# Optimization experiments

Measured on AMD Instinct MI355X. Metric: run time of the kernel, lower is better.

## Reference

```python
"""Hybrid parallel-head-group backbone for a diffusion / flow-matching generator over latent tokens.

Inputs:  x (BATCH, SEQ, D_MODEL) noisy latent tokens on a GRID_W-wide grid, c (BATCH, D_MODEL) conditioning,
         ctx (BATCH, CTX_LEN, D_MODEL) context tokens (un-noised prefix), c_ctx (D_MODEL,) learned context modulation vector,
         plus stacked per-layer weights.
Output:  (BATCH, SEQ, D_MODEL) final-RMSNormed latent stream after DEPTH layers.
Each layer: adaLN-modulated RMSNorm -> single combined input projection -> four parallel head groups
(short gated conv | 2-D Fourier | windowed GQA with sink + context keys | chunked spatial-gating MLP)
-> concat -> output projection -> gated residual; then adaLN-modulated RMSNorm -> SwiGLU -> gated residual.
"""
import jax, jax.numpy as jnp
from jax import lax

D_MODEL = 2048
BATCH = 16
SEQ = 2048
DEPTH = 4

GRID_W = 64
CTX_LEN = 256
EPS = 1e-6
NEG = -1e30

MIX_WIDTH = D_MODEL
CONV_WIDTH = MIX_WIDTH // 4
FOURIER_WIDTH = MIX_WIDTH // 4
FOURIER_GROUPS = 4
HEAD_DIM = 64
ATTN_WIDTH = MIX_WIDTH // 4
ATTN_HEADS = ATTN_WIDTH // HEAD_DIM
ATTN_KV_HEADS = ATTN_HEADS // 4
KV_WIDTH = ATTN_KV_HEADS * HEAD_DIM
WINDOW = 128
BLOCK = 128
SCALE = HEAD_DIM ** -0.5
ROPE_THETA = 10000.0
MLP_WIDTH = MIX_WIDTH // 4
MLP_GROUPS = 4
CHUNK = 128
D_FF = -(-8 * D_MODEL // (3 * 256)) * 256

OFF_AX = 0
OFF_AB = OFF_AX + CONV_WIDTH
OFF_AC = OFF_AB + CONV_WIDTH
OFF_F = OFF_AC + CONV_WIDTH
OFF_Q = OFF_F + FOURIER_WIDTH
OFF_K = OFF_Q + ATTN_WIDTH
OFF_V = OFF_K + KV_WIDTH
OFF_U = OFF_V + KV_WIDTH
OFF_MV = OFF_U + MLP_WIDTH
N_PROJ = OFF_MV + MLP_WIDTH


def rmsnorm(x, g):
    xf = x.astype(jnp.float32)
    y = xf * lax.rsqrt(jnp.mean(xf * xf, axis=-1, keepdims=True) + EPS)
    return (y * g.astype(jnp.float32)).astype(x.dtype)


def short_conv(xt, gb, gc, w_conv):
    z = gc * xt
    zp = jnp.pad(z, ((0, 0), (1, 1), (0, 0)))
    y = zp[:, :-2] * w_conv[0] + zp[:, 1:-1] * w_conv[1] + zp[:, 2:] * w_conv[2]
    return gb * y


def fourier_mix(z):
    b, n_pos, _ = z.shape
    zg = z.reshape(b, n_pos, FOURIER_GROUPS, FOURIER_WIDTH // FOURIER_GROUPS).astype(jnp.float32)
    f = jnp.fft.fftn(zg, axes=(1, 3), norm='ortho')
    return jnp.real(f).astype(z.dtype).reshape(b, n_pos, FOURIER_WIDTH)


def axial_rope(t, row, col):
    half = HEAD_DIM // 2
    quarter = half // 2
    inv = ROPE_THETA ** (-jnp.arange(quarter, dtype=jnp.float32) / quarter)

    def rot(ta, pos):
        ang = pos.astype(jnp.float32)[:, None] * inv[None, :]
        cs = jnp.cos(ang)[None, :, None, :].astype(t.dtype)
        sn = jnp.sin(ang)[None, :, None, :].astype(t.dtype)
        t1, t2 = ta[..., :quarter], ta[..., quarter:]
        return jnp.concatenate([t1 * cs - t2 * sn, t2 * cs + t1 * sn], axis=-1)

    return jnp.concatenate([rot(t[..., :half], row), rot(t[..., half:], col)], axis=-1)


def latent_attention(q, k, v, kc, vc, sink):
    b, n_pos = q.shape[0], q.shape[1]
    n_blk = n_pos // BLOCK
    lc = kc.shape[1]
    grp = ATTN_HEADS // ATTN_KV_HEADS
    qb = q.reshape(b, n_blk, BLOCK, ATTN_KV_HEADS, grp, HEAD_DIM)

    def band(t):
        tp = jnp.pad(t, ((0, 0), (BLOCK, BLOCK), (0, 0), (0, 0)))
        tp = tp.reshape(b, n_blk + 2, BLOCK, ATTN_KV_HEADS, HEAD_DIM)
        return jnp.concatenate([tp[:, :-2], tp[:, 1:-1], tp[:, 2:]], axis=2)

    kb, vb = band(k), band(v)
    s_loc = jnp.einsum('bnqkgd,bnjkd->bnkgqj', qb, kb).astype(jnp.float32) * SCALE
    s_ctx = jnp.einsum('bnqkgd,bckd->bnkgqc', qb, kc).astype(jnp.float32) * SCALE
    blk = jnp.arange(n_blk)[:, None, None]
    qpos = blk * BLOCK + jnp.arange(BLOCK)[None, :, None]
    kpos = (blk - 1) * BLOCK + jnp.arange(3 * BLOCK)[None, None, :]
    valid = (jnp.abs(qpos - kpos) <= WINDOW) & (kpos >= 0) & (kpos < n_pos)
    s_loc = jnp.where(valid[None, :, None, None], s_loc, NEG)
    sk = jnp.broadcast_to(sink.astype(jnp.float32).reshape(ATTN_KV_HEADS, grp)[None, None, :, :, None, None],
                          s_loc.shape[:-1] + (1,))
    probs = jax.nn.softmax(jnp.concatenate([s_loc, s_ctx, sk], axis=-1), axis=-1).astype(v.dtype)
    o = (jnp.einsum('bnkgqj,bnjkd->bnqkgd', probs[..., :3 * BLOCK], vb)
         + jnp.einsum('bnkgqc,bckd->bnqkgd', probs[..., 3 * BLOCK:3 * BLOCK + lc], vc))
    return o.reshape(b, n_pos, ATTN_WIDTH)


def context_attention(qc, kc, vc, sink):
    b, lc = qc.shape[0], qc.shape[1]
    grp = ATTN_HEADS // ATTN_KV_HEADS
    qg = qc.reshape(b, lc, ATTN_KV_HEADS, grp, HEAD_DIM)
    s = jnp.einsum('bqkgd,bckd->bkgqc', qg, kc).astype(jnp.float32) * SCALE
    sk = jnp.broadcast_to(sink.astype(jnp.float32).reshape(ATTN_KV_HEADS, grp)[None, :, :, None, None],
                          s.shape[:-1] + (1,))
    probs = jax.nn.softmax(jnp.concatenate([s, sk], axis=-1), axis=-1).astype(vc.dtype)
    o = jnp.einsum('bkgqc,bckd->bqkgd', probs[..., :lc], vc)
    return o.reshape(b, lc, ATTN_WIDTH)


def chunk_mlp(u, v, w_s, b_s):
    b, n_pos, _ = u.shape
    n_chunk = n_pos // CHUNK
    cg = MLP_WIDTH // MLP_GROUPS
    vf = v.reshape(b, n_chunk, CHUNK, MLP_GROUPS, cg).astype(jnp.float32)
    mu = jnp.mean(vf, axis=-1, keepdims=True)
    var = jnp.mean(jnp.square(vf - mu), axis=-1, keepdims=True)
    vn = ((vf - mu) * lax.rsqrt(var + EPS)).astype(v.dtype)
    mixed = jnp.einsum('gpq,bnqgc->bnpgc', w_s, vn) + b_s.T[None, None, :, :, None]
    return (u.reshape(b, n_chunk, CHUNK, MLP_GROUPS, cg) * mixed).reshape(b, n_pos, MLP_WIDTH)


def split_kv(pkv):
    b, n_pos = pkv.shape[0], pkv.shape[1]
    k = pkv[..., :KV_WIDTH].reshape(b, n_pos, ATTN_KV_HEADS, HEAD_DIM)
    v = pkv[..., KV_WIDTH:].reshape(b, n_pos, ATTN_KV_HEADS, HEAD_DIM)
    return k, v


def token_mixers(p, kc, vc, w_conv, w_s, b_s, sink, pos):
    b, n_pos = p.shape[0], p.shape[1]
    ya = short_conv(p[..., OFF_AX:OFF_AB], p[..., OFF_AB:OFF_AC], p[..., OFF_AC:OFF_F], w_conv)
    yb = fourier_mix(p[..., OFF_F:OFF_Q])
    q = p[..., OFF_Q:OFF_K].reshape(b, n_pos, ATTN_HEADS, HEAD_DIM)
    if pos is None:
        yc = context_attention(q, kc, vc, sink)
    else:
        row, col = pos
        k, v = split_kv(p[..., OFF_K:OFF_U])
        yc = latent_attention(axial_rope(q, row, col), axial_rope(k, row, col), v, kc, vc, sink)
    yd = chunk_mlp(jax.nn.gelu(p[..., OFF_U:OFF_MV]), jax.nn.gelu(p[..., OFF_MV:N_PROJ]), w_s, b_s)
    return jnp.concatenate([ya, yb, yc, yd], axis=-1)


def swiglu(h, w_gate, w_up, w_down):
    return (jax.nn.silu(h @ w_gate) * (h @ w_up)) @ w_down


def setup_inputs(seed: int = 0) -> dict:
    key = jax.random.key(seed)
    ks = jax.random.split(key, 18)
    f32 = jnp.float32
    nrm = lambda k, shape, s: jax.random.normal(k, shape, f32) * s
    return {
        'x': nrm(ks[0], (BATCH, SEQ, D_MODEL), 1.0),
        'c': nrm(ks[1], (BATCH, D_MODEL), 1.0),
        'ctx': nrm(ks[2], (BATCH, CTX_LEN, D_MODEL), 1.0),
        'c_ctx': nrm(ks[3], (D_MODEL,), 1.0),
        'w_ada': nrm(ks[4], (DEPTH, D_MODEL, 6 * D_MODEL), 0.5 * D_MODEL ** -0.5),
        'b_ada': nrm(ks[5], (DEPTH, 6 * D_MODEL), 0.02),
        'g_norm1': 1.0 + nrm(ks[6], (DEPTH, D_MODEL), 0.02),
        'w_in': nrm(ks[7], (DEPTH, D_MODEL, N_PROJ), D_MODEL ** -0.5),
        'w_conv': nrm(ks[8], (DEPTH, 3, CONV_WIDTH), 3 ** -0.5),
        'sink': nrm(ks[9], (DEPTH, ATTN_HEADS), 0.5),
        'w_s': nrm(ks[10], (DEPTH, MLP_GROUPS, CHUNK, CHUNK), CHUNK ** -0.5),
        'b_s': 1.0 + nrm(ks[11], (DEPTH, MLP_GROUPS, CHUNK), 0.1),
        'w_out': nrm(ks[12], (DEPTH, MIX_WIDTH, D_MODEL), MIX_WIDTH ** -0.5),
        'g_norm2': 1.0 + nrm(ks[13], (DEPTH, D_MODEL), 0.02),
        'w_gate': nrm(ks[14], (DEPTH, D_MODEL, D_FF), D_MODEL ** -0.5),
        'w_up': nrm(ks[15], (DEPTH, D_MODEL, D_FF), D_MODEL ** -0.5),
        'w_down': nrm(ks[16], (DEPTH, D_FF, D_MODEL), D_FF ** -0.5),
        'g_final': 1.0 + nrm(ks[17], (D_MODEL,), 0.02),
    }


def reference(x, c, ctx, c_ctx, w_ada, b_ada, g_norm1, w_in, w_conv, sink, w_s, b_s, w_out, g_norm2,
              w_gate, w_up, w_down, g_final):
    n_pos = x.shape[1]
    ROWS = n_pos // GRID_W
    row = jnp.repeat(jnp.arange(ROWS, dtype=jnp.int32), GRID_W)
    col = jnp.tile(jnp.arange(GRID_W, dtype=jnp.int32), ROWS)
    silu_c = jax.nn.silu(c)
    silu_cc = jax.nn.silu(c_ctx)
    xc = ctx
    for l in range(DEPTH):
        last = l == DEPTH - 1
        mod = (silu_c @ w_ada[l] + b_ada[l])[:, None, :]
        mod_c = silu_cc @ w_ada[l] + b_ada[l]
        sh1, sc1, gt1, sh2, sc2, gt2 = jnp.split(mod, 6, axis=-1)
        csh1, csc1, cgt1, csh2, csc2, cgt2 = jnp.split(mod_c, 6, axis=-1)
        h = rmsnorm(x, g_norm1[l]) * (1 + sc1) + sh1
        hc = rmsnorm(xc, g_norm1[l]) * (1 + csc1) + csh1
        if last:
            kc, vc = split_kv(hc @ w_in[l][:, OFF_K:OFF_U])
        else:
            pc = hc @ w_in[l]
            kc, vc = split_kv(pc[..., OFF_K:OFF_U])
            yc_ctx = token_mixers(pc, kc, vc, w_conv[l], w_s[l], b_s[l], sink[l], None)
            xc_new = xc + cgt1 * (yc_ctx @ w_out[l])
            hc2 = rmsnorm(xc_new, g_norm2[l]) * (1 + csc2) + csh2
            xc_next = xc_new + cgt2 * swiglu(hc2, w_gate[l], w_up[l], w_down[l])
        p = h @ w_in[l]
        y = token_mixers(p, kc, vc, w_conv[l], w_s[l], b_s[l], sink[l], (row, col))
        x = x + gt1 * (y @ w_out[l])
        h2 = rmsnorm(x, g_norm2[l]) * (1 + sc2) + sh2
        x = x + gt2 * swiglu(h2, w_gate[l], w_up[l], w_down[l])
        if not last:
            xc = xc_next
    return rmsnorm(x, g_final)
```

## Files before the change

### kernel.hip

```cpp
#include <hip/hip_runtime.h>
#include <cstdio>
#include <cstdint>
namespace pg8 {
#define PG8_LAS __attribute__((address_space(3)))
typedef unsigned short bf16_t;
typedef short bf16x8 __attribute__((ext_vector_type(8)));
typedef float f32x4 __attribute__((ext_vector_type(4)));
typedef unsigned u32x4 __attribute__((ext_vector_type(4)));
constexpr int BM = 256, BK = 64, HALF = 128, HTB = HALF * BK * 2  , STAGE_BYTES = 8 * HTB, NXCD = 8, WGM = 8;

__host__ __device__ __forceinline__ int lds_byte(int r, int c) { const int st = (r >> 4) * 2 + (c >> 5), rr = r & 15, cc = c & 31, ob = rr * 64 + cc * 2; return st * 1024 + (ob ^ (((ob >> 9) & 1) << 5)); }
__host__ __device__ __forceinline__ void stage_rc(int b, int& R, int& C) { const int st = b / 1024, sb = b % 1024, swz = sb ^ (((sb >> 9) & 1) << 5); R = (st >> 1) * 16 + swz / 64; C = (st & 1) * 32 + (swz % 64) / 2; }
__host__ __device__ __forceinline__ int perm32(int rho) { const int n = rho >> 4, i = rho & 15; return 8 * (i >> 2) + 4 * n + (i & 3); }

struct Unit { int pm, pn; };
struct Gemm { const bf16_t* A; const bf16_t* Bt; int M, N, K, lda, ldb; };

struct StaticOrder {
    int nM, nN, nwg, G, c;
    __host__ __device__ void init(int M, int N, int G_, int c_) { nM = M / BM; nN = N / BM; nwg = nM * nN; G = G_; c = c_; }
    __host__ __device__ bool next(int i, Unit& u) const {
        const long L = (long)i * G + c; if (L >= nwg) return false;
        int wgid = (int)L; { const int q = nwg / NXCD, r = nwg % NXCD, xcd = wgid % NXCD, off = wgid / NXCD; wgid = (xcd < r ? xcd * (q + 1) : r * (q + 1) + (xcd - r) * q) + off; }
        const int nig = WGM * nN, gid = wgid / nig, fm = gid * WGM, gsz = (nM - fm) < WGM ? (nM - fm) : WGM;
        u.pm = fm + ((wgid % nig) % gsz); u.pn = (wgid % nig) / gsz; return true;
    }
    __device__ __forceinline__ void a_ready(const Unit&) const {}
    __device__ __forceinline__ void done(const Unit&) const {}
};

struct OrderIn : StaticOrder {
    int extra;
    __host__ __device__ bool next(int i, Unit& u) const {
        const long L = (long)i * G + c; if (L < nwg) return StaticOrder::next(i, u);
        const long j = L - nwg; if (j >= extra) return false;
        u.pm = 128 + (int)j; u.pn = 10; return true;
    }
};
__device__ __forceinline__ unsigned cvt_pk_bf16(float lo, float hi) { unsigned r; asm volatile("v_cvt_pk_bf16_f32 %0, %1, %2" : "=v"(r) : "v"(lo), "v"(hi)); return r; }
typedef float f32x2 __attribute__((ext_vector_type(2)));
__device__ __forceinline__ float silu_f(float x) { return x * __builtin_amdgcn_rcpf(1.0f + __expf(-x)); }
struct EpiP {
    static constexpr bool PERM = true, AFTER_DRAIN = false;
    bf16_t* O; int ldc;
    __device__ __forceinline__ void operator()(const f32x4 (&acc)[2][2][4][2], const Unit& u, int wr, int wc, int fr, int fq) const {
        const int row0 = u.pm * BM + wr * 64 + fr, col0 = u.pn * BM + wc * 32 + 8 * fq;
#pragma unroll
        for (int ai = 0; ai < 2; ++ai)
#pragma unroll
            for (int m = 0; m < 4; ++m) { bf16_t* rowp = O + (size_t)(row0 + ai * HALF + m * 16) * ldc + col0;
#pragma unroll
                for (int bj = 0; bj < 2; ++bj) { const f32x4 v0 = acc[ai][bj][m][0], v1 = acc[ai][bj][m][1];
                    u32x4 w; w.x = cvt_pk_bf16(v0[0], v0[1]); w.y = cvt_pk_bf16(v0[2], v0[3]); w.z = cvt_pk_bf16(v1[0], v1[1]); w.w = cvt_pk_bf16(v1[2], v1[3]);
                    *(u32x4*)(rowp + bj * HALF) = w; } }
    }
};
struct EpiDelta {
    static constexpr bool PERM = true, AFTER_DRAIN = false;
    bf16_t* O; const float* modl; int goff;
    __device__ __forceinline__ void operator()(const f32x4 (&acc)[2][2][4][2], const Unit& u, int wr, int wc, int fr, int fq) const {
        const int b = u.pm < 128 ? (u.pm >> 3) : 16;
        const float* gate = modl + (size_t)b * 12288 + goff;
        const int row0 = u.pm * BM + wr * 64 + fr, col0 = u.pn * BM + wc * 32 + 8 * fq;
        f32x4 gv[2][2];
#pragma unroll
        for (int bj = 0; bj < 2; ++bj)
#pragma unroll
            for (int n = 0; n < 2; ++n) gv[bj][n] = *(const f32x4*)(gate + col0 + bj * HALF + 4 * n);
#pragma unroll
        for (int ai = 0; ai < 2; ++ai)
#pragma unroll
            for (int m = 0; m < 4; ++m) { bf16_t* rowp = O + (size_t)(row0 + ai * HALF + m * 16) * 2048 + col0;
#pragma unroll
                for (int bj = 0; bj < 2; ++bj) { const f32x4 v0 = acc[ai][bj][m][0] * gv[bj][0], v1 = acc[ai][bj][m][1] * gv[bj][1];
                    u32x4 w; w.x = cvt_pk_bf16(v0[0], v0[1]); w.y = cvt_pk_bf16(v0[2], v0[3]); w.z = cvt_pk_bf16(v1[0], v1[1]); w.w = cvt_pk_bf16(v1[2], v1[3]);
                    *(u32x4*)(rowp + bj * HALF) = w; } }
    }
};
struct EpiGU {
    static constexpr bool PERM = true, AFTER_DRAIN = false;
    bf16_t* O;
    __device__ __forceinline__ void operator()(const f32x4 (&acc)[2][2][4][2], const Unit& u, int wr, int wc, int fr, int fq) const {
        const int row0 = u.pm * BM + wr * 64 + fr, col0 = u.pn * HALF + wc * 32 + 8 * fq;
#pragma unroll
        for (int ai = 0; ai < 2; ++ai)
#pragma unroll
            for (int m = 0; m < 4; ++m) { bf16_t* rowp = O + (size_t)(row0 + ai * HALF + m * 16) * 5632 + col0;
                const f32x4 g0 = acc[ai][0][m][0], g1 = acc[ai][0][m][1], u0 = acc[ai][1][m][0], u1 = acc[ai][1][m][1];
                u32x4 w;
                w.x = cvt_pk_bf16(silu_f(g0[0]) * u0[0], silu_f(g0[1]) * u0[1]); w.y = cvt_pk_bf16(silu_f(g0[2]) * u0[2], silu_f(g0[3]) * u0[3]);
                w.z = cvt_pk_bf16(silu_f(g1[0]) * u1[0], silu_f(g1[1]) * u1[1]); w.w = cvt_pk_bf16(silu_f(g1[2]) * u1[2], silu_f(g1[3]) * u1[3]);
                *(u32x4*)rowp = w; }
    }
// ... 145 lines not shown
#undef PG8_LDB
#undef PG8_MMA
#undef PG8_WAIT_V
#undef PG8_WAIT_L
#undef PG8_BAR
#undef PG8_SCHED
}
}
#define GAS __attribute__((address_space(1)))
#define LAS __attribute__((address_space(3)))
typedef unsigned short bf16_t;
typedef unsigned u32x4 __attribute__((ext_vector_type(4)));
typedef unsigned u32x2 __attribute__((ext_vector_type(2)));
typedef float f32x4 __attribute__((ext_vector_type(4)));
typedef float f32x2 __attribute__((ext_vector_type(2)));

constexpr int D = 2048, NBATCH = 16, SEQ = 2048, DEPTH = 4, CTXL = 256;
constexpr int ML = NBATCH * SEQ, MC = NBATCH * CTXL, MT = ML + MC;
constexpr int NPROJ = 3840, DFF = 5632, NGU = 2 * DFF, MODW = 6 * D;
constexpr int OFF_AX = 0, OFF_AB = 512, OFF_AC = 1024, OFF_F = 1536, OFF_Q = 2048, OFF_K = 2560, OFF_V = 2688, OFF_U = 2816, OFF_MV = 3328;
constexpr float EPS = 1e-6f;
constexpr int NWAVES = 8, NTHREADS = 512;

constexpr size_t al256(size_t x) { return (x + 255) & ~(size_t)255; }
constexpr size_t WS_CTL = 0, CTL_ZERO_BYTES = 1u << 20;
constexpr size_t WS_WIN = CTL_ZERO_BYTES;
constexpr size_t WS_WOUT = WS_WIN + (size_t)DEPTH * NPROJ * D * 2;
constexpr size_t WS_WGU = WS_WOUT + (size_t)DEPTH * D * D * 2;
constexpr size_t WS_WDN = WS_WGU + (size_t)DEPTH * NGU * D * 2;
constexpr size_t WS_MOD = WS_WDN + (size_t)DEPTH * D * DFF * 2;
constexpr size_t WS_MODP = al256(WS_MOD + (size_t)DEPTH * 17 * MODW * 4);
constexpr size_t WS_XS = al256(WS_MODP + (size_t)DEPTH * 8 * 17 * MODW * 4);
constexpr size_t WS_H = WS_XS + (size_t)MT * D * 4;
constexpr size_t WS_P = WS_H + (size_t)MT * D * 2;
constexpr size_t WS_Y = WS_P + (size_t)MT * NPROJ * 2;
constexpr size_t WS_HF = WS_P;
constexpr size_t WS_TT = WS_Y + (size_t)MT * D * 2;
static_assert(WS_HF + (size_t)MT * DFF * 2 <= WS_TT, "hf overlay");
constexpr size_t WS_TTC = WS_TT + (size_t)NBATCH * 512 * 4096 * 2;
constexpr size_t WS_DFTN = WS_TTC + (size_t)NBATCH * 512 * 512 * 2;
constexpr size_t WS_DFTC = WS_DFTN + (size_t)2048 * 4096 * 2;
constexpr size_t WS_ROPE = WS_DFTC + (size_t)256 * 512 * 2;
constexpr size_t WS_CSBD = WS_ROPE + (size_t)2048 * 32 * 8;
constexpr size_t WS_DL = WS_CSBD + (size_t)1024 * 512 * 2;
constexpr size_t WS_END = WS_DL + (size_t)MT * D * 2;
constexpr int CW_BAR = 4096;

constexpr int LDS_BYTES = 147456;
constexpr int LDSCTL_OFF = 146432, MISC_OFF = LDSCTL_OFF;

#define LDS_WAIT() asm volatile("s_waitcnt lgkmcnt(0)" ::: "memory")
__device__ __forceinline__ float bf2f(unsigned b) { return __uint_as_float(b << 16); }
__device__ __forceinline__ unsigned f2bf(float f) { unsigned u = __float_as_uint(f); return (u + 0x7fffu + ((u >> 16) & 1u)) >> 16; }
__device__ __forceinline__ unsigned pk2(float lo, float hi) { return f2bf(lo) | (f2bf(hi) << 16); }
__device__ __forceinline__ void unpack8(const u32x4 w, float* o) {
    o[0] = __uint_as_float(w.x << 16); o[1] = __uint_as_float(w.x & 0xffff0000u); o[2] = __uint_as_float(w.y << 16); o[3] = __uint_as_float(w.y & 0xffff0000u);
    o[4] = __uint_as_float(w.z << 16); o[5] = __uint_as_float(w.z & 0xffff0000u); o[6] = __uint_as_float(w.w << 16); o[7] = __uint_as_float(w.w & 0xffff0000u);
}
__device__ __forceinline__ float wave_sum(float v) {
#pragma unroll
    for (int o = 1; o < 64; o <<= 1) v += __shfl_xor(v, o);
    return v;
}
__device__ __forceinline__ float gelu_tanh(float x) {
    const float u = 0.7978845608028654f * (x + 0.044715f * x * x * x);
    const float e = __expf(2.0f * u);
    const float t = 1.0f - 2.0f * __builtin_amdgcn_rcpf(1.0f + e);
    return 0.5f * x * (1.0f + t);
}
#define XB_TMO      128
#define XB_XCNT(j)  (256  + 64 * (j))
#define XB_XSUB(j)  (1280 + 64 * (j))
#define XB_XGEN(j)  (2304 + 64 * (j))
#define XB_TOP      3328
#define XB_TOPGEN   3392
#define XCD_BAR_WORDS 3456
#define XB_SPIN_CAP (1u << 18)

__device__ __forceinline__ unsigned xb_ld(unsigned* p)              { return __hip_atomic_load(p, __ATOMIC_RELAXED, __HIP_MEMORY_SCOPE_AGENT); }
__device__ __forceinline__ unsigned xb_add(unsigned* p, unsigned v) { return __hip_atomic_fetch_add(p, v, __ATOMIC_RELAXED, __HIP_MEMORY_SCOPE_AGENT); }
__device__ __forceinline__ unsigned xb_xcc_id() { return (unsigned)__builtin_amdgcn_s_getreg((3 << 11) | 20) & 0xFu; }
#define XB_SPIN(cond, bar) do { unsigned _sp = 0; while (cond) { __builtin_amdgcn_s_sleep(1); \
    if ((++_sp & 255u) == 0u) { if (xb_ld(&(bar)[XB_TMO])) break; if (_sp > XB_SPIN_CAP) { atomicAdd(&(bar)[XB_TMO], 1u); break; } } } } while (0)

struct XcdBarrier {
    unsigned* bar; unsigned x;
    volatile LAS unsigned* st;
};

__device__ __forceinline__ XcdBarrier xcd_barrier_post(unsigned* bar, volatile LAS unsigned* st) {
    XcdBarrier b; b.bar = bar; b.x = xb_xcc_id(); b.st = st;
    if (threadIdx.x == 0) (void)xb_add(&bar[XB_XCNT(b.x)], 1u);
    return b;
}
__device__ __forceinline__ void xcd_barrier_complete(unsigned* bar, unsigned x, unsigned& nloc, unsigned& nx) {
    const unsigned G = gridDim.x * gridDim.y * gridDim.z;
    unsigned sum, cnt, mine, sp = 0u;
    for (;;) {
        sum = 0u; cnt = 0u; mine = 0u;
#pragma unroll
        for (unsigned j = 0; j < 16; ++j) { const unsigned c = xb_ld(&bar[XB_XCNT(j)]); sum += c; cnt += (c > 0u) ? 1u : 0u; mine = (j == x) ? c : mine; }
        if (sum == G) break;
        __builtin_amdgcn_s_sleep(1);
        if ((++sp & 255u) == 0u) { if (xb_ld(&bar[XB_TMO])) break; if (sp > XB_SPIN_CAP) { atomicAdd(&bar[XB_TMO], 1u); break; } }
    }
    nloc = mine > 0u ? mine : 1u; nx = cnt > 0u ? cnt : 1u;
}
// ... 215 lines not shown
            else { const int which = fq >> 1, sub = fq & 1; float t1[8], t2[8];
                unpack8(*(const u32x4*)(qp + 32 * s + 8 * sub), t1); unpack8(*(const u32x4*)(qp + 32 * s + 16 + 8 * sub), t2);
                float o[8];
#pragma unroll
                for (int i = 0; i < 8; ++i) { const f32x2 cs = rope[qpos * 32 + s * 16 + sub * 8 + i]; o[i] = which == 0 ? (t1[i] * cs.x - t2[i] * cs.y) : (t2[i] * cs.x + t1[i] * cs.y); }
                u32x4 w; w.x = pk2(o[0], o[1]); w.y = pk2(o[2], o[3]); w.z = pk2(o[4], o[5]); w.w = pk2(o[6], o[7]);
                Qf[qblk][s] = __builtin_bit_cast(bf16x8_t, w); }
        }
    }
    f32x4 O[4][4]; float mrun[4], lsum[4];
    const float sk = sinkl[h] * L2E;
#pragma unroll
    for (int qblk = 0; qblk < 4; ++qblk) { mrun[qblk] = sk; lsum[qblk] = fq == 0 ? 1.0f : 0.0f;
#pragma unroll
        for (int db = 0; db < 4; ++db) O[qblk][db] = (f32x4){0.f, 0.f, 0.f, 0.f}; }
    const int ntiles = isctx ? 4 : 10;
#pragma unroll 1
    for (int t = 0; t < ntiles; ++t) {
        bool local; int k0;
        if (isctx) { local = false; k0 = t * 64; } else if (t < 6) { local = true; k0 = (qb - 1) * 128 + t * 64; } else { local = false; k0 = (t - 6) * 64; }
        if (local && (k0 < 0 || k0 >= 2048)) continue;
        __syncthreads();
        { const int j = tid >> 3, part = tid & 7, half = part >> 2, which = (part >> 1) & 1, sub = part & 1;
          const size_t rowk = local ? (size_t)b * 2048 + k0 + j : (size_t)ML + b * 256 + k0 + j;
          const bf16_t* kp = P + rowk * NPROJ + OFF_K + kvh * 64; const bf16_t* vp = P + rowk * NPROJ + OFF_V + kvh * 64 + part * 8;
          const u32x4 vraw = *(const u32x4*)vp;
          u32x4 kw;
          if (local) { float t1[8], t2[8], ko[8]; const int kpos = k0 + j;
              unpack8(*(const u32x4*)(kp + half * 32 + sub * 8), t1); unpack8(*(const u32x4*)(kp + half * 32 + 16 + sub * 8), t2);
#pragma unroll
              for (int i = 0; i < 8; ++i) { const f32x2 cs = rope[kpos * 32 + half * 16 + sub * 8 + i]; ko[i] = which == 0 ? (t1[i] * cs.x - t2[i] * cs.y) : (t2[i] * cs.x + t1[i] * cs.y); }
              kw.x = pk2(ko[0], ko[1]); kw.y = pk2(ko[2], ko[3]); kw.z = pk2(ko[4], ko[5]); kw.w = pk2(ko[6], ko[7]); }
          else kw = *(const u32x4*)(kp + part * 8);
          *(LAS u32x4*)(Ks + j * ATT_LD + part * 8) = kw;
          const unsigned vw[4] = {vraw.x, vraw.y, vraw.z, vraw.w};
#pragma unroll
          for (int i = 0; i < 4; ++i) { Vt[(part * 8 + 2 * i) * ATT_LD + j] = (bf16_t)(vw[i] & 0xffffu); Vt[(part * 8 + 2 * i + 1) * ATT_LD + j] = (bf16_t)(vw[i] >> 16); }
        }
        __syncthreads();
#pragma unroll 1
        for (int kb = 0; kb < 64; kb += 32) {
            const int kmin = k0 + kb;
            if (local && (kmin + 31 < p0 - 128 || kmin > p0 + 63 + 128)) continue;
            bf16x8_t Kf[2][2];
#pragma unroll
            for (int blk = 0; blk < 2; ++blk)
#pragma unroll
                for (int s = 0; s < 2; ++s) Kf[blk][s] = *(const LAS bf16x8_t*)(Ks + (kb + 16 * blk + fr) * ATT_LD + 32 * s + 8 * fq);
            bf16x8_t Vf[4];
#pragma unroll
            for (int db = 0; db < 4; ++db) { const LAS bf16_t* vp = Vt + (16 * db + fr) * ATT_LD + kb + 4 * fq;
                const bf16x4_t lo = *(const LAS bf16x4_t*)vp, hi = *(const LAS bf16x4_t*)(vp + 16);
                Vf[db] = __builtin_shufflevector(lo, hi, 0, 1, 2, 3, 4, 5, 6, 7); }
#pragma unroll
            for (int qblk = 0; qblk < 4; ++qblk) {
                f32x4 S0 = (f32x4){0.f, 0.f, 0.f, 0.f}, S1 = S0;
                S0 = __builtin_amdgcn_mfma_f32_16x16x32_bf16(Kf[0][0], Qf[qblk][0], S0, 0, 0, 0); S0 = __builtin_amdgcn_mfma_f32_16x16x32_bf16(Kf[0][1], Qf[qblk][1], S0, 0, 0, 0);
                S1 = __builtin_amdgcn_mfma_f32_16x16x32_bf16(Kf[1][0], Qf[qblk][0], S1, 0, 0, 0); S1 = __builtin_amdgcn_mfma_f32_16x16x32_bf16(Kf[1][1], Qf[qblk][1], S1, 0, 0, 0);
                float sv[8]; bool valid[8];
                const int qpos = p0 + qblk * 16 + fr;
#pragma unroll
                for (int r = 0; r < 4; ++r) { sv[r] = S0[r] * QS; sv[4 + r] = S1[r] * QS;
                    int d0 = qpos - (kmin + 4 * fq + r); d0 = d0 < 0 ? -d0 : d0; int d1 = qpos - (kmin + 16 + 4 * fq + r); d1 = d1 < 0 ? -d1 : d1;
                    valid[r] = !local || d0 <= 128; valid[4 + r] = !local || d1 <= 128; }
                float cm = -3.0e38f;
#pragma unroll
                for (int r = 0; r < 8; ++r) cm = fmaxf(cm, valid[r] ? sv[r] : -3.0e38f);
                cm = fmaxf(cm, __shfl_xor(cm, 16)); cm = fmaxf(cm, __shfl_xor(cm, 32));
                const float mnew = fmaxf(mrun[qblk], cm), sc = exp2f(mrun[qblk] - mnew);
                float pp[8], ps = 0.f;
#pragma unroll
                for (int r = 0; r < 8; ++r) { pp[r] = valid[r] ? exp2f(sv[r] - mnew) : 0.f; ps += pp[r]; }
                lsum[qblk] = lsum[qblk] * sc + ps; mrun[qblk] = mnew;
                u32x4 pw; pw.x = pk2(pp[0], pp[1]); pw.y = pk2(pp[2], pp[3]); pw.z = pk2(pp[4], pp[5]); pw.w = pk2(pp[6], pp[7]);
                const bf16x8_t Pf = __builtin_bit_cast(bf16x8_t, pw);
#pragma unroll
                for (int db = 0; db < 4; ++db) { O[qblk][db] = O[qblk][db] * sc; O[qblk][db] = __builtin_amdgcn_mfma_f32_16x16x32_bf16(Vf[db], Pf, O[qblk][db], 0, 0, 0); }
            }
        }
    }
#pragma unroll
    for (int qblk = 0; qblk < 4; ++qblk) {
        float l = lsum[qblk]; l += __shfl_xor(l, 16); l += __shfl_xor(l, 32);
        const float rl = 1.0f / l;
        const int qpos = p0 + qblk * 16 + fr;
        const size_t rowq = isctx ? (size_t)ML + b * 256 + qpos : (size_t)b * 2048 + qpos;
        bf16_t* yp = Y + rowq * D + 1024 + h * 64 + 4 * fq;
#pragma unroll
        for (int db = 0; db < 4; ++db) { const f32x4 o = O[qblk][db] * rl; u32x2 w; w.x = pk2(o[0], o[1]); w.y = pk2(o[2], o[3]); *(u32x2*)(yp + 16 * db) = w; }
    }
}
__device__ __forceinline__ void mix_attn(const bf16_t* P, bf16_t* Y, const f32x2* rope, const float* sinkl, int nitems, LAS unsigned char* lds, int vcu, int G, int tid) {
    for (int it = vcu; it < nitems; it += G) {
        if (it < 512) { const int b = it >> 5, kvh = (it >> 4) & 1, qb = it & 15; attn_item(P, Y, rope, sinkl, b, kvh, qb, false, lds, tid); }
        else { const int r = it - 512, b = r >> 2, kvh = (r >> 1) & 1, qb = r & 1; attn_item(P, Y, rope, sinkl, b, kvh, qb, true, lds, tid); }
    }
    __syncthreads();
}
__device__ __forceinline__ void mix_mlp(const bf16_t* __restrict__ P, const float* __restrict__ w_s  , const float* __restrict__ b_s  , bf16_t* __restrict__ Y, int nrows, LAS unsigned char* lds, int vcu, int G, int tid) {
    LAS float* vn = (LAS float*)lds; LAS float* wsm = vn + 128 * 128;
    for (int it = vcu; it < (nrows / 128) * 4; it += G) {
        const int ch = it >> 2, g = it & 3; const size_t row0 = (size_t)ch * 128;
        __syncthreads();
        for (int i = tid; i < 128 * 128; i += NTHREADS) wsm[(i >> 7) * 129 + (i & 127)] = w_s[g * 16384 + i];
        const int p = tid >> 2, cp = tid & 3;
        const bf16_t* pr = P + (row0 + p) * NPROJ;
        { float vv[32];
#pragma unroll
          for (int j = 0; j < 4; ++j) unpack8(*(const u32x4*)(pr + OFF_MV + g * 128 + cp * 32 + 8 * j), vv + 8 * j);
          float s = 0.f;
#pragma unroll
          for (int i = 0; i < 32; ++i) { vv[i] = gelu_tanh(vv[i]); s += vv[i]; }
          s += __shfl_xor(s, 1); s += __shfl_xor(s, 2);
          const float mean = s * (1.0f / 128.0f); float qq = 0.f;
#pragma unroll
          for (int i = 0; i < 32; ++i) { vv[i] -= mean; qq += vv[i] * vv[i]; }
          qq += __shfl_xor(qq, 1); qq += __shfl_xor(qq, 2);
          const float rstd = 1.0f / sqrtf(qq * (1.0f / 128.0f) + EPS);
#pragma unroll
          for (int i = 0; i < 32; i += 4) *(LAS f32x4*)(vn + p * 128 + cp * 32 + i) = (f32x4){vv[i] * rstd, vv[i + 1] * rstd, vv[i + 2] * rstd, vv[i + 3] * rstd}; }
        __syncthreads();
        float acc[32];
#pragma unroll
        for (int i = 0; i < 32; ++i) acc[i] = 0.f;
        for (int qi = 0; qi < 128; ++qi) { const float w = wsm[p * 129 + qi];
#pragma unroll
            for (int i = 0; i < 32; i += 4) { const f32x4 x = *(const LAS f32x4*)(vn + qi * 128 + cp * 32 + i); acc[i] += w * x.x; acc[i + 1] += w * x.y; acc[i + 2] += w * x.z; acc[i + 3] += w * x.w; } }
        const float bias = b_s[g * 128 + p];
        float uu[32];
#pragma unroll
        for (int j = 0; j < 4; ++j) unpack8(*(const u32x4*)(pr + OFF_U + g * 128 + cp * 32 + 8 * j), uu + 8 * j);
        bf16_t* yp = Y + (row0 + p) * D + 1536 + g * 128 + cp * 32;
#pragma unroll
        for (int i = 0; i < 32; i += 8) { float o[8];
#pragma unroll
            for (int e = 0; e < 8; ++e) o[e] = gelu_tanh(uu[i + e]) * (acc[i + e] + bias);
            u32x4 w; w.x = pk2(o[0], o[1]); w.y = pk2(o[2], o[3]); w.z = pk2(o[4], o[5]); w.w = pk2(o[6], o[7]);
            *(u32x4*)(yp + i) = w; }
    }
    __syncthreads();
}
constexpr int PH_LAYER0 = 2, PH_PER_LAYER = 8, PH_FINAL = PH_LAYER0 + DEPTH * PH_PER_LAYER, NPH = PH_FINAL + 1;
#ifndef PROBE_DUP
#define PROBE_DUP 0
#endif
#ifndef MK_ONE_LAUNCH
#define MK_ONE_LAUNCH 1
#endif
struct Args { const float* in[18]; float* out; unsigned char* ws; int ph_lo, ph_hi, use_bar, pad; };
__global__ void __launch_bounds__(NTHREADS, 2) fwd(Args a) {
    extern __shared__ __attribute__((aligned(16))) unsigned char lds_raw[];
    LAS unsigned char* lds = (LAS unsigned char*)lds_raw;
    volatile LAS unsigned* MISC = (volatile LAS unsigned*)(lds + MISC_OFF);
    const int G = gridDim.x, bx = blockIdx.x, vcu = (G % 8 == 0) ? (bx % 8) * (G / 8) + bx / 8 : bx;
    const int NGW = G * NWAVES; const size_t NT = (size_t)G * NTHREADS;
#define TID_VARS int tid = threadIdx.x; asm volatile("" : "+v"(tid)); const int lane = tid & 63, wave = __builtin_amdgcn_readfirstlane(tid >> 6), gw = vcu * NWAVES + wave; const size_t gtid = (size_t)vcu * NTHREADS + tid; (void)lane; (void)gw; (void)gtid
    unsigned char* ws = a.ws;
    unsigned* ctl = (unsigned*)(ws + WS_CTL);
    for (int u = threadIdx.x; u < (LDS_BYTES - LDSCTL_OFF) / 4; u += NTHREADS) ((LAS unsigned*)(lds + LDSCTL_OFF))[u] = 0u;
    __syncthreads();
    XcdBarrier bar; bar.bar = ctl + CW_BAR; bar.x = 0; bar.st = nullptr;
    if (a.use_bar) bar = xcd_barrier_post(ctl + CW_BAR, MISC + 8);
    const int lo = a.ph_lo, hi = a.ph_hi;
#define IN(k) (lo <= (k) && (k) < hi)
#define SEAM(k) do { if (IN(k) && IN((k) + 1)) xcd_barrier(bar); } while (0)
#define REP(bit) for (int rep_ = 0; rep_ < (((PROBE_DUP) >> (bit)) & 1) + 1; ++rep_)
#define REPBAR() do { if (rep_ == 0 && a.use_bar && PROBE_DUP) xcd_barrier(bar); } while (0)
    const float* x = a.in[0]; const float* cvec = a.in[1]; const float* ctx = a.in[2]; const float* c_ctx = a.in[3]; const float* w_ada = a.in[4]; const float* b_ada = a.in[5];
    const float* g_norm1 = a.in[6]; const float* w_in = a.in[7]; const float* w_conv = a.in[8]; const float* sink = a.in[9]; const float* w_s = a.in[10]; const float* b_s = a.in[11];
    const float* w_out = a.in[12]; const float* g_norm2 = a.in[13]; const float* w_gate = a.in[14]; const float* w_up = a.in[15]; const float* w_down = a.in[16]; const float* g_final = a.in[17];
    bf16_t* WIN = (bf16_t*)(ws + WS_WIN); bf16_t* WOUT = (bf16_t*)(ws + WS_WOUT); bf16_t* WGU = (bf16_t*)(ws + WS_WGU); bf16_t* WDN = (bf16_t*)(ws + WS_WDN);
    float* MOD = (float*)(ws + WS_MOD); float* MODP = (float*)(ws + WS_MODP); float* XS = (float*)(ws + WS_XS);
    bf16_t* H = (bf16_t*)(ws + WS_H); bf16_t* P = (bf16_t*)(ws + WS_P); bf16_t* Y = (bf16_t*)(ws + WS_Y); bf16_t* HF = (bf16_t*)(ws + WS_HF);
    bf16_t* TT = (bf16_t*)(ws + WS_TT); bf16_t* TTC = (bf16_t*)(ws + WS_TTC); bf16_t* DFTN = (bf16_t*)(ws + WS_DFTN); bf16_t* DFTC = (bf16_t*)(ws + WS_DFTC);
    f32x2* ROPE = (f32x2*)(ws + WS_ROPE); bf16_t* CSBD = (bf16_t*)(ws + WS_CSBD); bf16_t* DL = (bf16_t*)(ws + WS_DL);

    REP(8) { if (rep_) xcd_barrier(bar);
    if (IN(0)) { TID_VARS;
        LAS float* scr = (LAS float*)(lds + wave * 17408);
        p0_modp(cvec, c_ctx, w_ada, MODP, scr, gw, NGW, lane);
        p0_transposes(w_in, w_out, w_gate, w_up, w_down, WIN, WOUT, WGU, WDN, scr, gw, NGW, lane);
        p0_tables(DFTN, DFTC, CSBD, ROPE, gtid, NT);
        SEAM(0);
    }
    if (IN(1)) { TID_VARS; p1_mod(MODP, b_ada, MOD, gtid, NT); SEAM(1); } }

    for (int l = 0; l < DEPTH; ++l) {
        const int pb = PH_LAYER0 + l * PH_PER_LAYER;
        const float* modl = MOD + (size_t)l * 17 * MODW;
        const bool lastl = (l == DEPTH - 1);
        const int Mrows = lastl ? ML : MT;
        if (IN(pb + 0)) { TID_VARS;
            if (l == 0) resnorm_rows<false, false>(x, ctx, nullptr, nullptr, g_norm1, modl, 0, D, H, MT, gw, NGW, lane);
            else resnorm_rows<true, true>(XS, XS + (size_t)ML * D, DL, XS, g_norm1 + l * D, modl, 0, D, H, MT, gw, NGW, lane);
            SEAM(pb + 0); }
        REP(1) { if (rep_) xcd_barrier(bar);
        if (IN(pb + 1)) {
            pg8::Gemm g{H, WIN + (size_t)l * NPROJ * D, Mrows, NPROJ, D, D, D}; pg8::OrderIn S; S.init(Mrows, NPROJ, G, bx); S.extra = lastl ? 16 : 0;
            pg8::EpiP E{P, NPROJ};
            pg8::gemm_phase<pg8::EpiP, pg8::OrderIn, true, true>(lds, g, S, E);
            SEAM(pb + 1);
        } }
        REP(2) { if (rep_) xcd_barrier(bar);
        if (IN(pb + 2)) {
            { pg8::Gemm g{CSBD, P + OFF_F, 1024, Mrows, 512, 512, NPROJ}; pg8::StaticOrder S; S.init(1024, Mrows, G, bx);
              pg8::EpiFour1 E{TT, TTC};
              pg8::gemm_phase<pg8::EpiFour1, pg8::StaticOrder, true, true>(lds, g, S, E); }
            TID_VARS;
            mix_conv(P, w_conv + (size_t)l * 3 * 512, Y, Mrows, gtid, NT);
            mix_attn(P, Y, ROPE, sink + l * 8, lastl ? 512 : 576, lds, vcu, G, tid);
            mix_mlp(P, w_s + (size_t)l * 4 * 128 * 128, b_s + (size_t)l * 4 * 128, Y, Mrows, lds, vcu, G, tid);
            SEAM(pb + 2);
        } }
        REP(3) { if (rep_) xcd_barrier(bar);
        if (IN(pb + 3)) {
            { pg8::Gemm g{DFTN, TT, 2048, 8192, 4096, 4096, 4096}; pg8::StaticOrder S; S.init(2048, 8192, G, bx);
              pg8::EpiFour E{Y, 1.0f / 512.0f, 0, 2048};
              pg8::gemm_phase<pg8::EpiFour, pg8::StaticOrder, true, true>(lds, g, S, E); }
            if (!lastl) { pg8::Gemm g{DFTC, TTC, 256, 8192, 512, 512, 512}; pg8::StaticOrder S; S.init(256, 8192, G, bx);
              pg8::EpiFour E{Y, 0.005524271728019903f  , ML, 256};
              pg8::gemm_phase<pg8::EpiFour, pg8::StaticOrder, true, true>(lds, g, S, E); }
            SEAM(pb + 3);
        } }
        REP(4) { if (rep_) xcd_barrier(bar);
        if (IN(pb + 4)) {
            pg8::Gemm g{Y, WOUT + (size_t)l * D * D, Mrows, D, D, D, D}; pg8::StaticOrder S; S.init(Mrows, D, G, bx);
            pg8::EpiDelta E{DL, modl, 2 * D};
            pg8::gemm_phase<pg8::EpiDelta, pg8::StaticOrder, true, true>(lds, g, S, E);
            SEAM(pb + 4);
        } }
        if (IN(pb + 5)) { TID_VARS;
            resnorm_rows<true, true>(l == 0 ? x : XS, l == 0 ? ctx : XS + (size_t)ML * D, DL, XS, g_norm2 + l * D, modl, 3 * D, 4 * D, H, Mrows, gw, NGW, lane);
            SEAM(pb + 5); }
        REP(6) { if (rep_) xcd_barrier(bar);
        if (IN(pb + 6)) {
            pg8::Gemm g{H, WGU + (size_t)l * NGU * D, Mrows, NGU, D, D, D}; pg8::StaticOrder S; S.init(Mrows, NGU, G, bx);
            pg8::EpiGU E{HF};
            pg8::gemm_phase<pg8::EpiGU, pg8::StaticOrder, true, true>(lds, g, S, E);
            SEAM(pb + 6);
        } }
        REP(7) { if (rep_) xcd_barrier(bar);
        if (IN(pb + 7)) {
            pg8::Gemm g{HF, WDN + (size_t)l * D * DFF, Mrows, D, DFF, DFF, DFF}; pg8::StaticOrder S; S.init(Mrows, D, G, bx);
            pg8::EpiDelta E{DL, modl, 5 * D};
            pg8::gemm_phase<pg8::EpiDelta, pg8::StaticOrder, true, true>(lds, g, S, E);
            SEAM(pb + 7);
        } }
    }
    if (IN(PH_FINAL)) { TID_VARS; final_rows(XS, DL, g_final, a.out, gw, NGW, lane); }
#undef IN
#undef SEAM
}

extern "C" void kernel_launch(void* const* d_in, const int* in_sizes, int n_in, void* d_out, int out_size, void* d_ws, size_t ws_size, hipStream_t stream) {
    static int grid = 0;
    if (grid == 0) {
        if (n_in != 18 || in_sizes[0] != ML * D || out_size != ML * D || ws_size < WS_END) { fprintf(stderr, "kernel_launch: unexpected shapes: n_in %d in0 %d out %d ws %zu (need %zu)\n", n_in, n_in > 0 ? in_sizes[0] : -1, out_size, ws_size, (size_t)WS_END); grid = -1; return; }
        int dev = 0, cus = 0, per_cu = 0;
        if (hipGetDevice(&dev) != hipSuccess || hipDeviceGetAttribute(&cus, hipDeviceAttributeMultiprocessorCount, dev) != hipSuccess) { fprintf(stderr, "kernel_launch: device query failed\n"); grid = -1; return; }
        if (hipFuncSetAttribute((const void*)fwd, hipFuncAttributeMaxDynamicSharedMemorySize, LDS_BYTES) != hipSuccess) { fprintf(stderr, "kernel_launch: hipFuncSetAttribute failed\n"); grid = -1; return; }
        if (hipOccupancyMaxActiveBlocksPerMultiprocessor(&per_cu, (const void*)fwd, NTHREADS, LDS_BYTES) != hipSuccess || per_cu < 1) fprintf(stderr, "kernel_launch: note: occupancy query reports %d workgroups per CU\n", per_cu);
        (void)hipGetLastError();
        grid = cus;
    }
// ... 15 lines not shown
```

Before: 15.09 ms.

## Move spatial-gating MLP to MFMA, streamline attention masking, use hardware bf16 converts

The chunked spatial-gating MLP mixer now stages its weights and a transposed, normalized value tile as bf16 in LDS and computes the 128x128 mix with MFMA instructions instead of a scalar fp32 FMA loop. In windowed attention, the distance mask is only computed for key blocks that can actually fall outside the window, and masked scores become -inf. The score scaling is folded into an FMA inside the native exp2. Packed bf16 conversion helpers now use the compiler's hardware convert instead of inline asm and manual rounding. REP probe wrappers are added around the mixer sub-phases; the lower-precision bf16 MLP math and the changed rounding path could shift numerics slightly.

```diff
diff --git a/kernel.hip b/kernel.hip
--- a/kernel.hip
+++ b/kernel.hip
@@ -37,8 +37,9 @@
         u.pm = 128 + (int)j; u.pn = 10; return true;
     }
 };
-__device__ __forceinline__ unsigned cvt_pk_bf16(float lo, float hi) { unsigned r; asm volatile("v_cvt_pk_bf16_f32 %0, %1, %2" : "=v"(r) : "v"(lo), "v"(hi)); return r; }
 typedef float f32x2 __attribute__((ext_vector_type(2)));
+typedef __bf16 bf16x2_hw __attribute__((ext_vector_type(2)));
+__device__ __forceinline__ unsigned cvt_pk_bf16(float lo, float hi) { const f32x2 v = {lo, hi}; const bf16x2_hw b = __builtin_convertvector(v, bf16x2_hw); return __builtin_bit_cast(unsigned, b); }
 __device__ __forceinline__ float silu_f(float x) { return x * __builtin_amdgcn_rcpf(1.0f + __expf(-x)); }
 struct EpiP {
     static constexpr bool PERM = true, AFTER_DRAIN = false;
@@ -290,7 +291,8 @@
 #define LDS_WAIT() asm volatile("s_waitcnt lgkmcnt(0)" ::: "memory")
 __device__ __forceinline__ float bf2f(unsigned b) { return __uint_as_float(b << 16); }
 __device__ __forceinline__ unsigned f2bf(float f) { unsigned u = __float_as_uint(f); return (u + 0x7fffu + ((u >> 16) & 1u)) >> 16; }
-__device__ __forceinline__ unsigned pk2(float lo, float hi) { return f2bf(lo) | (f2bf(hi) << 16); }
+typedef __bf16 bf16x2_hw __attribute__((ext_vector_type(2)));
+__device__ __forceinline__ unsigned pk2(float lo, float hi) { const f32x2 v = {lo, hi}; const bf16x2_hw b = __builtin_convertvector(v, bf16x2_hw); return __builtin_bit_cast(unsigned, b); }
 __device__ __forceinline__ void unpack8(const u32x4 w, float* o) {
     o[0] = __uint_as_float(w.x << 16); o[1] = __uint_as_float(w.x & 0xffff0000u); o[2] = __uint_as_float(w.y << 16); o[3] = __uint_as_float(w.y & 0xffff0000u);
     o[4] = __uint_as_float(w.z << 16); o[5] = __uint_as_float(w.z & 0xffff0000u); o[6] = __uint_as_float(w.w << 16); o[7] = __uint_as_float(w.w & 0xffff0000u);
@@ -612,25 +614,25 @@
             for (int db = 0; db < 4; ++db) { const LAS bf16_t* vp = Vt + (16 * db + fr) * ATT_LD + kb + 4 * fq;
                 const bf16x4_t lo = *(const LAS bf16x4_t*)vp, hi = *(const LAS bf16x4_t*)(vp + 16);
                 Vf[db] = __builtin_shufflevector(lo, hi, 0, 1, 2, 3, 4, 5, 6, 7); }
+            const bool needmask = local && ((kmin + 31) - p0 > 128 || (p0 + 63) - kmin > 128);
 #pragma unroll
             for (int qblk = 0; qblk < 4; ++qblk) {
                 f32x4 S0 = (f32x4){0.f, 0.f, 0.f, 0.f}, S1 = S0;
                 S0 = __builtin_amdgcn_mfma_f32_16x16x32_bf16(Kf[0][0], Qf[qblk][0], S0, 0, 0, 0); S0 = __builtin_amdgcn_mfma_f32_16x16x32_bf16(Kf[0][1], Qf[qblk][1], S0, 0, 0, 0);
                 S1 = __builtin_amdgcn_mfma_f32_16x16x32_bf16(Kf[1][0], Qf[qblk][0], S1, 0, 0, 0); S1 = __builtin_amdgcn_mfma_f32_16x16x32_bf16(Kf[1][1], Qf[qblk][1], S1, 0, 0, 0);
-                float sv[8]; bool valid[8];
-                const int qpos = p0 + qblk * 16 + fr;
-#pragma unroll
-                for (int r = 0; r < 4; ++r) { sv[r] = S0[r] * QS; sv[4 + r] = S1[r] * QS;
-                    int d0 = qpos - (kmin + 4 * fq + r); d0 = d0 < 0 ? -d0 : d0; int d1 = qpos - (kmin + 16 + 4 * fq + r); d1 = d1 < 0 ? -d1 : d1;
-                    valid[r] = !local || d0 <= 128; valid[4 + r] = !local || d1 <= 128; }
-                float cm = -3.0e38f;
-#pragma unroll
-                for (int r = 0; r < 8; ++r) cm = fmaxf(cm, valid[r] ? sv[r] : -3.0e38f);
+                float sv[8];
+#pragma unroll
+                for (int r = 0; r < 4; ++r) { sv[r] = S0[r]; sv[4 + r] = S1[r]; }
+                if (needmask) { const int qpos = p0 + qblk * 16 + fr;
+#pragma unroll
+                    for (int r = 0; r < 4; ++r) { int d0 = qpos - (kmin + 4 * fq + r); d0 = d0 < 0 ? -d0 : d0; int d1 = qpos - (kmin + 16 + 4 * fq + r); d1 = d1 < 0 ? -d1 : d1;
+                        sv[r] = d0 <= 128 ? sv[r] : -__builtin_inff(); sv[4 + r] = d1 <= 128 ? sv[4 + r] : -__builtin_inff(); } }
+                float cm = fmaxf(fmaxf(fmaxf(sv[0], sv[1]), fmaxf(sv[2], sv[3])), fmaxf(fmaxf(sv[4], sv[5]), fmaxf(sv[6], sv[7])));
                 cm = fmaxf(cm, __shfl_xor(cm, 16)); cm = fmaxf(cm, __shfl_xor(cm, 32));
-                const float mnew = fmaxf(mrun[qblk], cm), sc = exp2f(mrun[qblk] - mnew);
+                const float mnew = fmaxf(mrun[qblk], cm * QS), sc = __builtin_amdgcn_exp2f(mrun[qblk] - mnew);
                 float pp[8], ps = 0.f;
 #pragma unroll
-                for (int r = 0; r < 8; ++r) { pp[r] = valid[r] ? exp2f(sv[r] - mnew) : 0.f; ps += pp[r]; }
+                for (int r = 0; r < 8; ++r) { pp[r] = __builtin_amdgcn_exp2f(__builtin_fmaf(sv[r], QS, -mnew)); ps += pp[r]; }
                 lsum[qblk] = lsum[qblk] * sc + ps; mrun[qblk] = mnew;
                 u32x4 pw; pw.x = pk2(pp[0], pp[1]); pw.y = pk2(pp[2], pp[3]); pw.z = pk2(pp[4], pp[5]); pw.w = pk2(pp[6], pp[7]);
                 const bf16x8_t Pf = __builtin_bit_cast(bf16x8_t, pw);
@@ -657,17 +659,23 @@
     }
     __syncthreads();
 }
+constexpr int MLP_LD = 136, MLP_WS = 0, MLP_VT = 128 * MLP_LD * 2;
 __device__ __forceinline__ void mix_mlp(const bf16_t* __restrict__ P, const float* __restrict__ w_s  , const float* __restrict__ b_s  , bf16_t* __restrict__ Y, int nrows, LAS unsigned char* lds, int vcu, int G, int tid) {
-    LAS float* vn = (LAS float*)lds; LAS float* wsm = vn + 128 * 128;
+    LAS bf16_t* Ws = (LAS bf16_t*)(lds + MLP_WS); LAS bf16_t* VnT = (LAS bf16_t*)(lds + MLP_VT);
+    const int lane = tid & 63, wave = __builtin_amdgcn_readfirstlane(tid >> 6), fr = lane & 15, fq = lane >> 4;
     for (int it = vcu; it < (nrows / 128) * 4; it += G) {
         const int ch = it >> 2, g = it & 3; const size_t row0 = (size_t)ch * 128;
         __syncthreads();
-        for (int i = tid; i < 128 * 128; i += NTHREADS) wsm[(i >> 7) * 129 + (i & 127)] = w_s[g * 16384 + i];
-        const int p = tid >> 2, cp = tid & 3;
-        const bf16_t* pr = P + (row0 + p) * NPROJ;
-        { float vv[32];
-#pragma unroll
-          for (int j = 0; j < 4; ++j) unpack8(*(const u32x4*)(pr + OFF_MV + g * 128 + cp * 32 + 8 * j), vv + 8 * j);
+        { const int p = tid >> 2, c0 = (tid & 3) * 32; const float* wp = w_s + (size_t)g * 16384 + p * 128 + c0;
+#pragma unroll
+          for (int j = 0; j < 4; ++j) { const f32x4 a = *(const f32x4*)(wp + 8 * j), b = *(const f32x4*)(wp + 8 * j + 4);
+              u32x4 w; w.x = pk2(a.x, a.y); w.y = pk2(a.z, a.w); w.z = pk2(b.x, b.y); w.w = pk2(b.z, b.w);
+              *(LAS u32x4*)(Ws + p * MLP_LD + c0 + 8 * j) = w; } }
+        { const int q = tid >> 2, cp = tid & 3;
+          const bf16_t* pr = P + (row0 + q) * NPROJ + OFF_MV + g * 128 + cp * 32;
+          float vv[32];
+#pragma unroll
+          for (int j = 0; j < 4; ++j) unpack8(*(const u32x4*)(pr + 8 * j), vv + 8 * j);
           float s = 0.f;
 #pragma unroll
           for (int i = 0; i < 32; ++i) { vv[i] = gelu_tanh(vv[i]); s += vv[i]; }
@@ -678,25 +686,25 @@
           qq += __shfl_xor(qq, 1); qq += __shfl_xor(qq, 2);
           const float rstd = 1.0f / sqrtf(qq * (1.0f / 128.0f) + EPS);
 #pragma unroll
-          for (int i = 0; i < 32; i += 4) *(LAS f32x4*)(vn + p * 128 + cp * 32 + i) = (f32x4){vv[i] * rstd, vv[i + 1] * rstd, vv[i + 2] * rstd, vv[i + 3] * rstd}; }
+          for (int i = 0; i < 32; ++i) VnT[(cp * 32 + i) * MLP_LD + q] = (bf16_t)f2bf(vv[i] * rstd); }
         __syncthreads();
-        float acc[32];
-#pragma unroll
-        for (int i = 0; i < 32; ++i) acc[i] = 0.f;
-        for (int qi = 0; qi < 128; ++qi) { const float w = wsm[p * 129 + qi];
-#pragma unroll
-            for (int i = 0; i < 32; i += 4) { const f32x4 x = *(const LAS f32x4*)(vn + qi * 128 + cp * 32 + i); acc[i] += w * x.x; acc[i + 1] += w * x.y; acc[i + 2] += w * x.z; acc[i + 3] += w * x.w; } }
-        const float bias = b_s[g * 128 + p];
-        float uu[32];
-#pragma unroll
-        for (int j = 0; j < 4; ++j) unpack8(*(const u32x4*)(pr + OFF_U + g * 128 + cp * 32 + 8 * j), uu + 8 * j);
-        bf16_t* yp = Y + (row0 + p) * D + 1536 + g * 128 + cp * 32;
-#pragma unroll
-        for (int i = 0; i < 32; i += 8) { float o[8];
-#pragma unroll
-            for (int e = 0; e < 8; ++e) o[e] = gelu_tanh(uu[i + e]) * (acc[i + e] + bias);
-            u32x4 w; w.x = pk2(o[0], o[1]); w.y = pk2(o[2], o[3]); w.z = pk2(o[4], o[5]); w.w = pk2(o[6], o[7]);
-            *(u32x4*)(yp + i) = w; }
+        bf16x8_t Wf[4];
+#pragma unroll
+        for (int ks = 0; ks < 4; ++ks) Wf[ks] = *(const LAS bf16x8_t*)(Ws + (16 * wave + fr) * MLP_LD + 32 * ks + 8 * fq);
+        const int p = 16 * wave + fr; const float bias = b_s[g * 128 + p];
+        const bf16_t* ur = P + (row0 + p) * NPROJ + OFF_U + g * 128 + 4 * fq;
+        bf16_t* yr = Y + (row0 + p) * D + 1536 + g * 128 + 4 * fq;
+#pragma unroll
+        for (int cb = 0; cb < 8; ++cb) {
+            f32x4 acc = (f32x4){0.f, 0.f, 0.f, 0.f};
+#pragma unroll
+            for (int ks = 0; ks < 4; ++ks) { const bf16x8_t Vf = *(const LAS bf16x8_t*)(VnT + (16 * cb + fr) * MLP_LD + 32 * ks + 8 * fq);
+                acc = __builtin_amdgcn_mfma_f32_16x16x32_bf16(Vf, Wf[ks], acc, 0, 0, 0); }
+            const u32x2 uw = *(const u32x2*)(ur + 16 * cb);
+            const float u0 = gelu_tanh(__uint_as_float(uw.x << 16)), u1 = gelu_tanh(__uint_as_float(uw.x & 0xffff0000u)), u2 = gelu_tanh(__uint_as_float(uw.y << 16)), u3 = gelu_tanh(__uint_as_float(uw.y & 0xffff0000u));
+            u32x2 w; w.x = pk2(u0 * (acc[0] + bias), u1 * (acc[1] + bias)); w.y = pk2(u2 * (acc[2] + bias), u3 * (acc[3] + bias));
+            *(u32x2*)(yr + 16 * cb) = w;
+        }
     }
     __syncthreads();
 }
@@ -763,13 +771,13 @@
         } }
         REP(2) { if (rep_) xcd_barrier(bar);
         if (IN(pb + 2)) {
-            { pg8::Gemm g{CSBD, P + OFF_F, 1024, Mrows, 512, 512, NPROJ}; pg8::StaticOrder S; S.init(1024, Mrows, G, bx);
+            REP(9) { pg8::Gemm g{CSBD, P + OFF_F, 1024, Mrows, 512, 512, NPROJ}; pg8::StaticOrder S; S.init(1024, Mrows, G, bx);
               pg8::EpiFour1 E{TT, TTC};
               pg8::gemm_phase<pg8::EpiFour1, pg8::StaticOrder, true, true>(lds, g, S, E); }
             TID_VARS;
-            mix_conv(P, w_conv + (size_t)l * 3 * 512, Y, Mrows, gtid, NT);
-            mix_attn(P, Y, ROPE, sink + l * 8, lastl ? 512 : 576, lds, vcu, G, tid);
-            mix_mlp(P, w_s + (size_t)l * 4 * 128 * 128, b_s + (size_t)l * 4 * 128, Y, Mrows, lds, vcu, G, tid);
+            REP(10) mix_conv(P, w_conv + (size_t)l * 3 * 512, Y, Mrows, gtid, NT);
+            REP(11) mix_attn(P, Y, ROPE, sink + l * 8, lastl ? 512 : 576, lds, vcu, G, tid);
+            REP(12) mix_mlp(P, w_s + (size_t)l * 4 * 128 * 128, b_s + (size_t)l * 4 * 128, Y, Mrows, lds, vcu, G, tid);
             SEAM(pb + 2);
         } }
         REP(3) { if (rep_) xcd_barrier(bar);
```

New measurement: 14.32 ms. -5.1%, faster.
